# Performance work log

Measured on AMD Instinct MI355X. Metric: run time of the kernel, lower is better.

## Reference

```python
"""Hybrid decoder residual block (macaron FFN / parallel gated token mixers / macaron FFN).

Per layer:
  x = x + 1/2 * SwiGLU_1(RMSNorm(x))
  h = RMSNorm(x)
  p = h @ W_in   (single combined projection, columns partitioned among the
                  short-conv channels [B | C | v_c] and the attention heads [q | k | v])
  conv branch : y_c = W_c_out( B * causal_depthwise_conv3( C * v_c ) )
  attn branch : y_a = W_a_out( SWA-GQA with sinks, window 128, QK-RMSNorm, NoPE )
  gates       : [g_c, g_a] = sigmoid(h @ W_g + b_g)   (per-channel, one per branch)
  x = x + W_out( g_c * y_c + g_a * y_a )
  x = x + 1/2 * SwiGLU_2(RMSNorm(x))

Inputs : x (BATCH, SEQ, D_MODEL) float32 plus per-layer weights stacked on a leading DEPTH axis.
Output : (BATCH, SEQ, D_MODEL).
"""
import jax, jax.numpy as jnp
from jax import lax

D_MODEL = 1024
BATCH = 32
SEQ = 2048
DEPTH = 1

CONV_WIDTH = D_MODEL
CONV_K = 3
N_Q_HEADS = 16
N_KV_HEADS = 2
HEAD_DIM = 64
ATTN_WIDTH = N_Q_HEADS * HEAD_DIM
KV_WIDTH = N_KV_HEADS * HEAD_DIM
GROUP = N_Q_HEADS // N_KV_HEADS
WINDOW = 128
BLOCK = 128
PROJ_WIDTH = 3 * CONV_WIDTH + ATTN_WIDTH + 2 * KV_WIDTH
D_FF = 2816
FFN_RESIDUAL = 0.5
N_BRANCHES = 2
EPS = 1e-6
NEG_INF = -1e30


def rms_norm(x, w):
    xf = x.astype(jnp.float32)
    y = xf * lax.rsqrt(jnp.mean(xf * xf, axis=-1, keepdims=True) + EPS)
    return (y * w.astype(jnp.float32)).astype(x.dtype)


def swiglu(x, w_gate, w_up, w_down):
    return (jax.nn.silu(x @ w_gate) * (x @ w_up)) @ w_down


def causal_depthwise_conv(z, w):
    S = z.shape[1]
    zp = jnp.pad(z, ((0, 0), (CONV_K - 1, 0), (0, 0)))
    y = zp[:, 0:S] * w[0]
    for k in range(1, CONV_K):
        y = y + zp[:, k:k + S] * w[k]
    return y


def sliding_window_attention(q, k, v, sinks):
    B, S = q.shape[0], q.shape[1]
    nb = S // BLOCK
    qb = q.reshape(B, nb, BLOCK, N_KV_HEADS, GROUP, HEAD_DIM)
    pad = jnp.zeros((B, BLOCK, N_KV_HEADS, HEAD_DIM), k.dtype)
    kp = jnp.concatenate([pad, k], axis=1).reshape(B, nb + 1, BLOCK, N_KV_HEADS, HEAD_DIM)
    vp = jnp.concatenate([pad, v], axis=1).reshape(B, nb + 1, BLOCK, N_KV_HEADS, HEAD_DIM)
    kb = jnp.concatenate([kp[:, :-1], kp[:, 1:]], axis=2)
    vb = jnp.concatenate([vp[:, :-1], vp[:, 1:]], axis=2)
    scale = HEAD_DIM ** -0.5
    scores = jnp.einsum('bnqhgd,bnkhd->bnhgqk', qb, kb).astype(jnp.float32) * scale
    qpos = jnp.arange(BLOCK)[:, None] + BLOCK
    kpos = jnp.arange(2 * BLOCK)[None, :]
    band = (kpos <= qpos) & (qpos - kpos < WINDOW)
    not_pad = (jnp.arange(nb)[:, None, None] > 0) | (kpos[None] >= BLOCK)
    mask = band[None] & not_pad
    scores = jnp.where(mask[None, :, None, None], scores, NEG_INF)
    sink = sinks.astype(jnp.float32).reshape(N_KV_HEADS, GROUP)[None, None, :, :, None, None]
    sink = jnp.broadcast_to(sink, scores.shape[:-1] + (1,))
    probs = jax.nn.softmax(jnp.concatenate([scores, sink], axis=-1), axis=-1)[..., :-1]
    out = jnp.einsum('bnhgqk,bnkhd->bnqhgd', probs.astype(v.dtype), vb)
    return out.reshape(B, S, ATTN_WIDTH)


def setup_inputs(seed: int = 0) -> dict:
    key = jax.random.key(seed)
    ks = jax.random.split(key, 24)
    L, D = DEPTH, D_MODEL

    def w(k, shape, fan_in):
        return jax.random.normal(k, shape, jnp.float32) * fan_in ** -0.5

    def gain(k, shape):
        return 1.0 + 0.05 * jax.random.normal(k, shape, jnp.float32)

    return {
        "x": jax.random.normal(ks[0], (BATCH, SEQ, D), jnp.float32),
        "ffn1_norm": gain(ks[1], (L, D)),
        "ffn1_w_gate": w(ks[2], (L, D, D_FF), D),
        "ffn1_w_up": w(ks[3], (L, D, D_FF), D),
        "ffn1_w_down": w(ks[4], (L, D_FF, D), D_FF),
        "mix_norm": gain(ks[5], (L, D)),
        "w_in": w(ks[6], (L, D, PROJ_WIDTH), D),
        "conv_w": w(ks[7], (L, CONV_K, CONV_WIDTH), CONV_K),
        "q_norm": gain(ks[8], (L, HEAD_DIM)),
        "k_norm": gain(ks[9], (L, HEAD_DIM)),
        "sinks": 0.5 * jax.random.normal(ks[10], (L, N_Q_HEADS), jnp.float32),
        "w_conv_out": w(ks[11], (L, CONV_WIDTH, D), CONV_WIDTH),
        "w_attn_out": w(ks[12], (L, ATTN_WIDTH, D), ATTN_WIDTH),
        "w_branch_gate": w(ks[13], (L, D, N_BRANCHES * D), D),
        "b_branch_gate": 0.02 * jax.random.normal(ks[14], (L, N_BRANCHES * D), jnp.float32),
        "w_out": w(ks[15], (L, D, D), D),
        "ffn2_norm": gain(ks[16], (L, D)),
        "ffn2_w_gate": w(ks[17], (L, D, D_FF), D),
        "ffn2_w_up": w(ks[18], (L, D, D_FF), D),
        "ffn2_w_down": w(ks[19], (L, D_FF, D), D_FF),
    }


def reference(x, ffn1_norm, ffn1_w_gate, ffn1_w_up, ffn1_w_down, mix_norm, w_in, conv_w,
              q_norm, k_norm, sinks, w_conv_out, w_attn_out, w_branch_gate, b_branch_gate,
              w_out, ffn2_norm, ffn2_w_gate, ffn2_w_up, ffn2_w_down):
    B, S = x.shape[0], x.shape[1]
    for l in range(DEPTH):
        x = x + FFN_RESIDUAL * swiglu(rms_norm(x, ffn1_norm[l]), ffn1_w_gate[l], ffn1_w_up[l], ffn1_w_down[l])

        h = rms_norm(x, mix_norm[l])
        p = h @ w_in[l]
        c0 = 3 * CONV_WIDTH
        gb, gc, vc = jnp.split(p[..., :c0], 3, axis=-1)
        q = p[..., c0:c0 + ATTN_WIDTH].reshape(B, S, N_Q_HEADS, HEAD_DIM)
        k = p[..., c0 + ATTN_WIDTH:c0 + ATTN_WIDTH + KV_WIDTH].reshape(B, S, N_KV_HEADS, HEAD_DIM)
        v = p[..., c0 + ATTN_WIDTH + KV_WIDTH:].reshape(B, S, N_KV_HEADS, HEAD_DIM)

        y_conv = (gb * causal_depthwise_conv(gc * vc, conv_w[l])) @ w_conv_out[l]

        q = rms_norm(q, q_norm[l])
        k = rms_norm(k, k_norm[l])
        y_attn = sliding_window_attention(q, k, v, sinks[l]) @ w_attn_out[l]

        g = jax.nn.sigmoid(h @ w_branch_gate[l] + b_branch_gate[l]).reshape(B, S, N_BRANCHES, D_MODEL)
        merged = g[:, :, 0] * y_conv + g[:, :, 1] * y_attn
        x = x + merged @ w_out[l]

        x = x + FFN_RESIDUAL * swiglu(rms_norm(x, ffn2_norm[l]), ffn2_w_gate[l], ffn2_w_up[l], ffn2_w_down[l])
    return x
```

## Files before the change

### kernel.hip

```cpp
#include <hip/hip_runtime.h>
#include <hip/hip_cooperative_groups.h>
#include <cstdio>
#include <cstdint>
namespace cg = cooperative_groups;

#ifndef MK_N_LAUNCHES
#define MK_N_LAUNCHES 1
#endif

#define LAS __attribute__((address_space(3)))
typedef unsigned short bf16_t;
typedef short bf16x8 __attribute__((ext_vector_type(8)));
typedef float f32x4 __attribute__((ext_vector_type(4)));
typedef float f32x16 __attribute__((ext_vector_type(16)));
typedef unsigned u32x4 __attribute__((ext_vector_type(4)));
typedef unsigned u32x2 __attribute__((ext_vector_type(2)));
typedef float f32x2_t __attribute__((ext_vector_type(2)));
typedef __bf16 bf16x2_t __attribute__((ext_vector_type(2)));

constexpr int M = 65536, D = 1024, FF = 2816, SEQ = 2048;
constexpr int NP = 6400;
constexpr int PC_C = 0, PC_VC = 1024, PC_B = 2048, PC_Q = 3072, PC_K = 4096, PC_V = 4224, PC_GC = 4352, PC_GA = 5376;
constexpr float EPS = 1e-6f;
constexpr float LOG2E = 1.4426950408889634f;

constexpr size_t MiB = 1u << 20;
constexpr size_t WS_W1 = 0;
constexpr size_t WS_W2 = 11 * MiB;
constexpr size_t WS_W3 = 17 * MiB;
constexpr size_t WS_W4 = 30 * MiB;
constexpr size_t WS_W5 = 34 * MiB;
constexpr size_t WS_W6 = 36 * MiB;
constexpr size_t WS_W7 = 47 * MiB;
constexpr size_t WS_PART1 = 53 * MiB;
constexpr size_t WS_PART2 = 57 * MiB;
constexpr size_t WS_XN = 64 * MiB;
constexpr size_t WS_P = 192 * MiB;
constexpr size_t WS_X2G = WS_P;
constexpr size_t WS_H = WS_P + 128 * MiB;
constexpr size_t WS_END = WS_P + 800 * MiB;

constexpr int RING_BYTES = 131072;
constexpr int LDS_BYTES = 147456;

__device__ __forceinline__ unsigned cvtpk(float lo, float hi) { f32x2_t v = {lo, hi}; bf16x2_t b = __builtin_convertvector(v, bf16x2_t); return __builtin_bit_cast(unsigned, b); }
__device__ __forceinline__ float bflo(unsigned w) { return __uint_as_float(w << 16); }
__device__ __forceinline__ float bfhi(unsigned w) { return __uint_as_float(w & 0xffff0000u); }
__device__ __forceinline__ float sigmoidf_(float z) { return __builtin_amdgcn_rcpf(1.f + __expf(-z)); }
__device__ __forceinline__ float rstd_from_parts(const float* p) {
    const f32x4 a = ((const f32x4*)p)[0], b = ((const f32x4*)p)[1], c = ((const f32x4*)p)[2], d = ((const f32x4*)p)[3];
    const float s = (((a.x + a.y) + (a.z + a.w)) + ((b.x + b.y) + (b.z + b.w))) + (((c.x + c.y) + (c.z + c.w)) + ((d.x + d.y) + (d.z + d.w)));
    return rsqrtf(s * (1.0f / 1024.0f) + EPS);
}

namespace pg8 {
constexpr int BM = 256, BK = 64, HALF = 128, HTB = HALF * BK * 2, STAGE_BYTES = 8 * HTB, NXCD = 8, WGM = 8;
__host__ __device__ __forceinline__ int lds_byte(int r, int c) { const int st = (r >> 4) * 2 + (c >> 5), rr = r & 15, cc = c & 31, ob = rr * 64 + cc * 2; return st * 1024 + (ob ^ (((ob >> 9) & 1) << 5)); }
__host__ __device__ __forceinline__ void stage_rc(int b, int& R, int& C) { const int st = b / 1024, sb = b % 1024, swz = sb ^ (((sb >> 9) & 1) << 5); R = (st >> 1) * 16 + swz / 64; C = (st & 1) * 32 + (swz % 64) / 2; }
__host__ __device__ __forceinline__ int perm32(int rho) { const int n = rho >> 4, i = rho & 15; return 8 * (i >> 2) + 4 * n + (i & 3); }

struct Unit { int pm, pn; };
struct Gemm { const bf16_t* A; const bf16_t* Bt; int lda, N, K; };

struct StaticOrder {
    int nM, nN, nwg, G, c;
    __device__ void init(int Mr, int N, int G_, int c_) { nM = Mr / BM; nN = N / BM; nwg = nM * nN; G = G_; c = c_; }
    __device__ bool next(int i, Unit& u) const {
        const long L = (long)i * G + c; if (L >= nwg) return false;
        int wgid = (int)L; { const int q = nwg / NXCD, r = nwg % NXCD, xcd = wgid % NXCD, off = wgid / NXCD; wgid = (xcd < r ? xcd * (q + 1) : r * (q + 1) + (xcd - r) * q) + off; }
        const int nig = WGM * nN, gid = wgid / nig, fm = gid * WGM, gsz = (nM - fm) < WGM ? (nM - fm) : WGM;
        u.pm = fm + ((wgid % nig) % gsz); u.pn = (wgid % nig) / gsz; return true;
    }
};

typedef f32x4 Acc[2][2][4][2];

struct EpiSwiglu {
    static constexpr bool HAS_MID = false; static constexpr int MID_T = -1;
    bf16_t* H; const float* part;
    __device__ __forceinline__ void mid(Acc&, const Unit&, int, int, int, int) const {}
    __device__ __forceinline__ void operator()(const Acc& acc, const Unit& u, int wr, int wc, int fr, int fq) const {
        const int row0 = u.pm * BM + wr * 64 + fr, col0 = u.pn * HALF + wc * 32 + 8 * fq;
#pragma unroll
        for (int ai = 0; ai < 2; ++ai)
#pragma unroll
            for (int m = 0; m < 4; ++m) {
                const int row = row0 + ai * HALF + m * 16;
                const float rs = part ? rstd_from_parts(part + (size_t)row * 16) : 1.0f;
                float h[8];
#pragma unroll
                for (int n = 0; n < 2; ++n)
#pragma unroll
                    for (int i = 0; i < 4; ++i) { const float g = acc[ai][0][m][n][i] * rs, up = acc[ai][1][m][n][i] * rs; h[4 * n + i] = g * sigmoidf_(g) * up; }
                u32x4 w; w.x = cvtpk(h[0], h[1]); w.y = cvtpk(h[2], h[3]); w.z = cvtpk(h[4], h[5]); w.w = cvtpk(h[6], h[7]);
                *(u32x4*)(H + (size_t)row * FF + col0) = w;
            }
    }
};

struct EpiResid {
    static constexpr bool HAS_MID = false; static constexpr int MID_T = -1;
    const float* base; float* out; float alpha; bf16_t* xg; const float* gnext; float* part;
    __device__ __forceinline__ void mid(Acc&, const Unit&, int, int, int, int) const {}
    __device__ __forceinline__ void operator()(const Acc& acc, const Unit& u, int wr, int wc, int fr, int fq) const {
        const int row0 = u.pm * BM + wr * 64 + fr, col0 = u.pn * BM + wc * 32 + 8 * fq;
        f32x4 gv[2][2];
#pragma unroll
        for (int bj = 0; bj < 2; ++bj)
#pragma unroll
            for (int n = 0; n < 2; ++n) gv[bj][n] = xg ? *(const f32x4*)(gnext + col0 + bj * HALF + 4 * n) : (f32x4){0.f, 0.f, 0.f, 0.f};
#pragma unroll
        for (int ai = 0; ai < 2; ++ai)
#pragma unroll
            for (int m = 0; m < 4; ++m) {
                const int row = row0 + ai * HALF + m * 16; float ss = 0.f;
#pragma unroll
                for (int bj = 0; bj < 2; ++bj) {
                    const size_t off = (size_t)row * D + col0 + bj * HALF;
                    const f32x4 b0 = *(const f32x4*)(base + off), b1 = *(const f32x4*)(base + off + 4);
                    const f32x4 v0 = b0 + acc[ai][bj][m][0] * alpha, v1 = b1 + acc[ai][bj][m][1] * alpha;
                    *(f32x4*)(out + off) = v0; *(f32x4*)(out + off + 4) = v1;
                    ss += (v0.x * v0.x + v0.y * v0.y) + (v0.z * v0.z + v0.w * v0.w) + (v1.x * v1.x + v1.y * v1.y) + (v1.z * v1.z + v1.w * v1.w);
                    if (xg) { const f32x4 a = v0 * gv[bj][0], b = v1 * gv[bj][1]; u32x4 w; w.x = cvtpk(a.x, a.y); w.y = cvtpk(a.z, a.w); w.z = cvtpk(b.x, b.y); w.w = cvtpk(b.z, b.w); *(u32x4*)(xg + off) = w; }
                }
                if (part) { ss += __shfl_xor(ss, 16); ss += __shfl_xor(ss, 32); if (fq == 0) part[(size_t)row * 16 + u.pn * 4 + wc] = ss; }
            }
    }
};

struct EpiProj {
    static constexpr bool HAS_MID = false; static constexpr int MID_T = -1;
    bf16_t* P; const float* part; const float* bias;
    __device__ __forceinline__ void mid(Acc&, const Unit&, int, int, int, int) const {}
    __device__ __forceinline__ void operator()(const Acc& acc, const Unit& u, int wr, int wc, int fr, int fq) const {
        const int row0 = u.pm * BM + wr * 64 + fr, col0 = u.pn * BM + wc * 32 + 8 * fq; const bool gate = u.pn >= 17;
        f32x4 bv[2][2];
#pragma unroll
        for (int bj = 0; bj < 2; ++bj)
#pragma unroll
            for (int n = 0; n < 2; ++n) bv[bj][n] = gate ? *(const f32x4*)(bias + (col0 - PC_GC) + bj * HALF + 4 * n) : (f32x4){0.f, 0.f, 0.f, 0.f};
#pragma unroll
        for (int ai = 0; ai < 2; ++ai)
#pragma unroll
            for (int m = 0; m < 4; ++m) {
                const int row = row0 + ai * HALF + m * 16; const float rs = rstd_from_parts(part + (size_t)row * 16);
#pragma unroll
                for (int bj = 0; bj < 2; ++bj) {
                    f32x4 v0 = acc[ai][bj][m][0] * rs + bv[bj][0], v1 = acc[ai][bj][m][1] * rs + bv[bj][1];
                    if (gate) { v0.x = sigmoidf_(v0.x); v0.y = sigmoidf_(v0.y); v0.z = sigmoidf_(v0.z); v0.w = sigmoidf_(v0.w); v1.x = sigmoidf_(v1.x); v1.y = sigmoidf_(v1.y); v1.z = sigmoidf_(v1.z); v1.w = sigmoidf_(v1.w); }
                    u32x4 w; w.x = cvtpk(v0.x, v0.y); w.y = cvtpk(v0.z, v0.w); w.z = cvtpk(v1.x, v1.y); w.w = cvtpk(v1.z, v1.w);
                    *(u32x4*)(P + (size_t)row * NP + col0 + bj * HALF) = w;
                }
            }
    }
};

struct EpiMix {
    static constexpr bool HAS_MID = true; static constexpr int MID_T = 16;
    const bf16_t* P; bf16_t* out;
    __device__ __forceinline__ void mid(Acc& acc, const Unit& u, int wr, int wc, int fr, int fq) const {
        int row0 = u.pm * BM + wr * 64 + fr; const int col0 = u.pn * BM + wc * 32 + 8 * fq;
        asm volatile("" : "+v"(row0));
#pragma unroll
        for (int ai = 0; ai < 2; ++ai)
#pragma unroll
            for (int m = 0; m < 4; ++m) {
                const int row = row0 + ai * HALF + m * 16;
#pragma unroll
                for (int bj = 0; bj < 2; ++bj) {
                    const bf16_t* pr = P + (size_t)row * NP + col0 + bj * HALF;
                    const u32x4 gc = *(const u32x4*)(pr + PC_GC), ga = *(const u32x4*)(pr + PC_GA);
                    f32x4 r0, r1;
                    r0.x = bflo(gc.x) * __builtin_amdgcn_rcpf(fmaxf(bflo(ga.x), 1e-30f)); r0.y = bfhi(gc.x) * __builtin_amdgcn_rcpf(fmaxf(bfhi(ga.x), 1e-30f));
                    r0.z = bflo(gc.y) * __builtin_amdgcn_rcpf(fmaxf(bflo(ga.y), 1e-30f)); r0.w = bfhi(gc.y) * __builtin_amdgcn_rcpf(fmaxf(bfhi(ga.y), 1e-30f));
                    r1.x = bflo(gc.z) * __builtin_amdgcn_rcpf(fmaxf(bflo(ga.z), 1e-30f)); r1.y = bfhi(gc.z) * __builtin_amdgcn_rcpf(fmaxf(bfhi(ga.z), 1e-30f));
                    r1.z = bflo(gc.w) * __builtin_amdgcn_rcpf(fmaxf(bflo(ga.w), 1e-30f)); r1.w = bfhi(gc.w) * __builtin_amdgcn_rcpf(fmaxf(bfhi(ga.w), 1e-30f));
                    acc[ai][bj][m][0] *= r0; acc[ai][bj][m][1] *= r1;
                }
                if (m & 1) asm volatile("" ::: "memory");
            }
    }
    __device__ __forceinline__ void operator()(const Acc& acc, const Unit& u, int wr, int wc, int fr, int fq) const {
        const int row0 = u.pm * BM + wr * 64 + fr, col0 = u.pn * BM + wc * 32 + 8 * fq;
#pragma unroll
        for (int ai = 0; ai < 2; ++ai)
#pragma unroll
            for (int m = 0; m < 4; ++m) {
                const int row = row0 + ai * HALF + m * 16;
#pragma unroll
                for (int bj = 0; bj < 2; ++bj) {
                    const u32x4 ga = *(const u32x4*)(P + (size_t)row * NP + col0 + bj * HALF + PC_GA);
                    f32x4 g0, g1;
                    g0.x = fmaxf(bflo(ga.x), 1e-30f); g0.y = fmaxf(bfhi(ga.x), 1e-30f); g0.z = fmaxf(bflo(ga.y), 1e-30f); g0.w = fmaxf(bfhi(ga.y), 1e-30f);
                    g1.x = fmaxf(bflo(ga.z), 1e-30f); g1.y = fmaxf(bfhi(ga.z), 1e-30f); g1.z = fmaxf(bflo(ga.w), 1e-30f); g1.w = fmaxf(bfhi(ga.w), 1e-30f);
                    const f32x4 v0 = acc[ai][bj][m][0] * g0, v1 = acc[ai][bj][m][1] * g1;
                    u32x4 w; w.x = cvtpk(v0.x, v0.y); w.y = cvtpk(v0.z, v0.w); w.z = cvtpk(v1.x, v1.y); w.w = cvtpk(v1.z, v1.w);
                    *(u32x4*)(out + (size_t)row * D + col0 + bj * HALF) = w;
                }
            }
    }
};

template <class Epi>
__device__ __forceinline__ void gemm_phase(LAS unsigned char* lds, const Gemm g, const StaticOrder& S, const Epi& E) {
    const int tid = threadIdx.x, wid = __builtin_amdgcn_readfirstlane(tid >> 6), lane = tid & 63, wr = wid >> 2, wc = wid & 3, fr = lane & 15, fq = lane >> 4;
    const int K = g.K, nt = K / BK, lda = g.lda;
    unsigned voffA[2], voffB[2];
#pragma unroll
    for (int i = 0; i < 2; ++i) { int R, C; stage_rc(tid * 16 + i * 8192, R, C); const int Rb = (R & ~31) + perm32(R & 31);
        voffA[i] = (unsigned)(R * lda + C) * 2u; voffB[i] = (unsigned)(Rb * K + C) * 2u; }
    const size_t kstep = (size_t)(BK * 2);
    const size_t hstepA = (size_t)HALF * lda * 2, hstepB = (size_t)HALF * K * 2;
    const size_t tstepA = 2 * hstepA, tstepB = 2 * hstepB;
    const unsigned ldsw = (unsigned)wid * 1024u;
    const int aoff = lds_byte(wr * 64 + fr, fq * 8), boff = lds_byte(wc * 32 + fr, fq * 8);
#define PG8_SA(b, h) (((b) * 2 + (h)) * HTB)
#define PG8_SB(b, h) ((4 + (b) * 2 + (h)) * HTB)
#define PG8_STAGE(bufoff, gbase, voff) do { _Pragma("unroll") for (int _i = 0; _i < 2; ++_i) \
        __builtin_amdgcn_global_load_lds((const unsigned*)((const char*)(gbase) + (voff)[_i]), (LAS unsigned*)(lds + (bufoff) + ldsw + _i * 8192), 16, 0, 0); } while (0)
#define PG8_LDA(dst, b, h) do { _Pragma("unroll") for (int m = 0; m < 4; ++m) _Pragma("unroll") for (int k = 0; k < 2; ++k) dst[m][k] = *(const LAS bf16x8*)(lds + PG8_SA(b, h) + aoff + m * 2048 + k * 1024); } while (0)
#define PG8_LDB(dst, b, h) do { _Pragma("unroll") for (int n = 0; n < 2; ++n) _Pragma("unroll") for (int k = 0; k < 2; ++k) dst[n][k] = *(const LAS bf16x8*)(lds + PG8_SB(b, h) + boff + n * 2048 + k * 1024); } while (0)
#define PG8_MMA(ai, bj, At, Bt) do { __builtin_amdgcn_s_setprio(1); _Pragma("unroll") for (int m = 0; m < 4; ++m) _Pragma("unroll") for (int n = 0; n < 2; ++n) _Pragma("unroll") for (int k = 0; k < 2; ++k) \
        acc[ai][bj][m][n] = __builtin_amdgcn_mfma_f32_16x16x32_bf16(Bt[n][k], At[m][k], acc[ai][bj][m][n], 0, 0, 0); __builtin_amdgcn_s_setprio(0); } while (0)
#define PG8_WAIT_V(n) asm volatile("s_waitcnt vmcnt(" #n ")" ::: "memory")
#define PG8_WAIT_L(n) asm volatile("s_waitcnt lgkmcnt(" #n ")" ::: "memory")
#define PG8_BAR __builtin_amdgcn_s_barrier()
#define PG8_SCHED __builtin_amdgcn_sched_barrier(0)
    Unit cur, nxt; int ui = 0;
    if (!S.next(0, cur)) return;
    Acc acc;
#pragma unroll
    for (int a = 0; a < 2; ++a)
#pragma unroll
        for (int b = 0; b < 2; ++b)
#pragma unroll
            for (int m = 0; m < 4; ++m)
#pragma unroll
                for (int n = 0; n < 2; ++n) acc[a][b][m][n] = (f32x4){0.f, 0.f, 0.f, 0.f};
    bf16x8 At[4][2], B0[2][2], B1[2][2];
    const char* cA = (const char*)g.A + (size_t)cur.pm * tstepA; const char* cB = (const char*)g.Bt + (size_t)cur.pn * tstepB;
    PG8_STAGE(PG8_SB(0, 0), cB, voffB); PG8_STAGE(PG8_SB(0, 1), cB + hstepB, voffB); PG8_STAGE(PG8_SA(0, 0), cA, voffA); PG8_STAGE(PG8_SA(0, 1), cA + hstepA, voffA);
    if (wr == 1) PG8_BAR;
    PG8_WAIT_V(2); PG8_BAR;
    PG8_STAGE(PG8_SB(1, 0), cB + kstep, voffB); PG8_STAGE(PG8_SA(1, 0), cA + kstep, voffA); PG8_STAGE(PG8_SB(1, 1), cB + hstepB + kstep, voffB);
    PG8_WAIT_V(6); PG8_BAR;
    for (;;) {
        const bool has_next = S.next(ui + 1, nxt);
        const char* nA = has_next ? (const char*)g.A + (size_t)nxt.pm * tstepA : cA; const char* nB = has_next ? (const char*)g.Bt + (size_t)nxt.pn * tstepB : cB;
        for (int t = 0; t < nt; t += 2) {
            if constexpr (Epi::HAS_MID) { if (t == Epi::MID_T) { E.mid(acc, cur, wr, wc, fr, fq); PG8_SCHED; } }
            const bool last = (t == nt - 2);
            const char* a1 = cA + (size_t)(t + 1) * kstep;
            const char* a2 = last ? nA : cA + (size_t)(t + 2) * kstep; const char* b2 = last ? nB : cB + (size_t)(t + 2) * kstep;
            const char* a3 = a2 + kstep; const char* b3 = b2 + kstep;
            PG8_LDB(B0, 0, 0); PG8_LDB(B1, 0, 1); PG8_SCHED; PG8_LDA(At, 0, 0); PG8_STAGE(PG8_SA(1, 1), a1 + hstepA, voffA);
            PG8_WAIT_V(8); PG8_WAIT_L(0); PG8_BAR; PG8_MMA(0, 0, At, B0); PG8_MMA(0, 1, At, B1); PG8_BAR; PG8_SCHED;
            PG8_LDA(At, 0, 1); PG8_STAGE(PG8_SB(0, 0), b2, voffB); PG8_STAGE(PG8_SB(0, 1), b2 + hstepB, voffB); PG8_STAGE(PG8_SA(0, 0), a2, voffA);
            PG8_WAIT_V(8); PG8_WAIT_L(0); PG8_BAR; PG8_MMA(1, 0, At, B0); PG8_MMA(1, 1, At, B1); PG8_BAR; PG8_SCHED;
            PG8_LDB(B0, 1, 0); PG8_LDB(B1, 1, 1); PG8_SCHED; PG8_LDA(At, 1, 0); PG8_STAGE(PG8_SA(0, 1), a2 + hstepA, voffA);
            PG8_WAIT_V(8); PG8_WAIT_L(0); PG8_BAR; PG8_MMA(0, 0, At, B0); PG8_MMA(0, 1, At, B1); PG8_BAR; PG8_SCHED;
            PG8_LDA(At, 1, 1); PG8_STAGE(PG8_SB(1, 0), b3, voffB); PG8_STAGE(PG8_SB(1, 1), b3 + hstepB, voffB); PG8_STAGE(PG8_SA(1, 0), a3, voffA);
            PG8_WAIT_V(8); PG8_WAIT_L(0); PG8_BAR; PG8_MMA(1, 0, At, B0); PG8_MMA(1, 1, At, B1); PG8_BAR; PG8_SCHED;
        }
        if (wr == 0) PG8_BAR;
        E(acc, cur, wr, wc, fr, fq);
        if (!has_next) break;
#pragma unroll
        for (int a = 0; a < 2; ++a)
#pragma unroll
            for (int b = 0; b < 2; ++b)
#pragma unroll
                for (int m = 0; m < 4; ++m)
#pragma unroll
                    for (int n = 0; n < 2; ++n) acc[a][b][m][n] = (f32x4){0.f, 0.f, 0.f, 0.f};
        cur = nxt; cA = nA; cB = nB; ++ui;
        if (wr == 1) PG8_BAR;
    }
    PG8_WAIT_V(0);
    PG8_BAR;
#undef PG8_SA
#undef PG8_SB
#undef PG8_STAGE
#undef PG8_LDA
#undef PG8_LDB
#undef PG8_MMA
#undef PG8_WAIT_V
#undef PG8_WAIT_L
#undef PG8_BAR
#undef PG8_SCHED
}
}

__device__ __forceinline__ float wave_sum(float v) {
#pragma unroll
    for (int o = 1; o < 64; o <<= 1) v += __shfl_xor(v, o);
    return v;
}
__device__ __forceinline__ void p0_transpose_item(const float* W, int N, bf16_t* WT, int ldk, int koff, int drow0, int k0, int n0, LAS float* scr, int lane) {
#pragma unroll 8
    for (int i = 0; i < 32; ++i) { const int kk = 2 * i + (lane >> 5); scr[kk * 33 + (lane & 31)] = W[(size_t)(k0 + kk) * N + n0 + (lane & 31)]; }
    asm volatile("s_waitcnt lgkmcnt(0)" ::: "memory");
    const int c = lane & 7;
#pragma unroll
    for (int j = 0; j < 4; ++j) { const int n = (lane >> 3) + 8 * j; const LAS float* s = scr + (8 * c) * 33 + n;
        u32x4 o; o.x = cvtpk(s[0 * 33], s[1 * 33]); o.y = cvtpk(s[2 * 33], s[3 * 33]); o.z = cvtpk(s[4 * 33], s[5 * 33]); o.w = cvtpk(s[6 * 33], s[7 * 33]);
        *(u32x4*)(WT + (size_t)(drow0 + n) * ldk + koff + k0 + 8 * c) = o; }
    asm volatile("s_waitcnt lgkmcnt(0)" ::: "memory");
}

namespace att {
constexpr int KPB = 144;
constexpr int VP = 260;
constexpr int LDS_K = 0, LDS_V = 36864, LDS_WS = 70144, LDS_OST = 72192, LDS_END = 104960;
__device__ __forceinline__ int crow(int r, int hi) { return (r & 3) + 8 * (r >> 2) + 4 * hi; }

__device__ __forceinline__ void attn_unit(LAS unsigned char* lds, bf16_t* P, const float* qn_w, const float* kn_w, const float* sinks, int unit, int tid, int wid, int lane) {
    const int hk = unit & 1, n = (unit >> 1) & 15, b = unit >> 5;
    const int T0 = n * 128; const size_t rowbase = (size_t)b * SEQ;
    {
        const int kk = tid >> 1, half = tid & 1; const int kp = T0 - 128 + kk;
        u32x4 kr[4], vr[4];
        if (kp >= 0) { const bf16_t* pr = P + (rowbase + kp) * NP + PC_K + hk * 64 + half * 32;
#pragma unroll
            for (int i = 0; i < 4; ++i) { kr[i] = *(const u32x4*)(pr + 8 * i); vr[i] = *(const u32x4*)(pr + 128 + 8 * i); } }
        else {
#pragma unroll
            for (int i = 0; i < 4; ++i) { kr[i] = (u32x4){0u, 0u, 0u, 0u}; vr[i] = (u32x4){0u, 0u, 0u, 0u}; } }
        float ss = 0.f;
#pragma unroll
        for (int i = 0; i < 4; ++i)
#pragma unroll
            for (int e = 0; e < 4; ++e) { const float a = bflo(kr[i][e]), c = bfhi(kr[i][e]); ss += a * a + c * c; }
        ss += __shfl_xor(ss, 1);
        const float rs = rsqrtf(ss * (1.0f / 64.0f) + EPS);
#pragma unroll
        for (int i = 0; i < 4; ++i) {
            const f32x4 w0 = *(const f32x4*)(kn_w + half * 32 + 8 * i), w1 = *(const f32x4*)(kn_w + half * 32 + 8 * i + 4);
            u32x4 o;
            o.x = cvtpk(bflo(kr[i].x) * rs * w0.x, bfhi(kr[i].x) * rs * w0.y); o.y = cvtpk(bflo(kr[i].y) * rs * w0.z, bfhi(kr[i].y) * rs * w0.w);
            o.z = cvtpk(bflo(kr[i].z) * rs * w1.x, bfhi(kr[i].z) * rs * w1.y); o.w = cvtpk(bflo(kr[i].w) * rs * w1.z, bfhi(kr[i].w) * rs * w1.w);
            *(LAS u32x4*)(lds + LDS_K + kk * KPB + half * 64 + 16 * i) = o;
        }
#pragma unroll
        for (int i = 0; i < 4; ++i)
#pragma unroll
            for (int e = 0; e < 8; ++e) {
                const unsigned short val = (unsigned short)((vr[i][e >> 1] >> (16 * (e & 1))) & 0xffffu);
                *(LAS unsigned short*)(lds + LDS_V + ((half * 32 + 8 * i + e) * VP + kk) * 2) = val;
            }
    }
    __syncthreads();
    const int h = hk * 8 + wid, r32 = lane & 31, hi = lane >> 5;
    const float sink2 = sinks[h] * LOG2E;
    LAS float* wsf = (LAS float*)(lds + LDS_WS) + wid * 64;
    LAS bf16_t* stg = (LAS bf16_t*)(lds + LDS_OST) + wid * 2048;
    const float NEG = -1e30f;
#pragma unroll 1
    for (int j = 0; j < 4; ++j) {
        bf16_t* qp = P + (rowbase + T0 + 32 * j + r32) * NP + PC_Q + h * 64;
        u32x4 qraw[4]; float ss = 0.f;
#pragma unroll
        for (int d0 = 0; d0 < 4; ++d0) { qraw[d0] = *(const u32x4*)(qp + 16 * d0 + 8 * hi);
#pragma unroll
            for (int e = 0; e < 4; ++e) { const float a = bflo(qraw[d0][e]), c = bfhi(qraw[d0][e]); ss += a * a + c * c; } }
        ss += __shfl_xor(ss, 32);
        const float rs = rsqrtf(ss * (1.0f / 64.0f) + EPS) * (0.125f * LOG2E);
        bf16x8 qr[4];
#pragma unroll
        for (int d0 = 0; d0 < 4; ++d0) {
            const f32x4 w0 = *(const f32x4*)(qn_w + 16 * d0 + 8 * hi), w1 = *(const f32x4*)(qn_w + 16 * d0 + 8 * hi + 4);
            u32x4 o;
            o.x = cvtpk(bflo(qraw[d0].x) * rs * w0.x, bfhi(qraw[d0].x) * rs * w0.y); o.y = cvtpk(bflo(qraw[d0].y) * rs * w0.z, bfhi(qraw[d0].y) * rs * w0.w);
            o.z = cvtpk(bflo(qraw[d0].z) * rs * w1.x, bfhi(qraw[d0].z) * rs * w1.y); o.w = cvtpk(bflo(qraw[d0].w) * rs * w1.z, bfhi(qraw[d0].w) * rs * w1.w);
            qr[d0] = __builtin_bit_cast(bf16x8, o);
        }
        f32x16 S[5];
#pragma unroll
        for (int c = 0; c < 5; ++c) {
            f32x16 p;
#pragma unroll
            for (int r = 0; r < 16; ++r) p[r] = 0.f;
#pragma unroll
            for (int d0 = 0; d0 < 4; ++d0) {
                const bf16x8 kf = *(const LAS bf16x8*)(lds + LDS_K + (32 * (j + c) + r32) * KPB + (16 * d0 + 8 * hi) * 2);
                p = __builtin_amdgcn_mfma_f32_32x32x16_bf16(kf, qr[d0], p, 0, 0, 0);
            }
            S[c] = p;
        }
#pragma unroll
        for (int r = 0; r < 16; ++r) { const int kl = crow(r, hi); if (!(kl > r32)) S[0][r] = NEG; if (!(kl <= r32)) S[4][r] = NEG; }
        if (n == 0) {
#pragma unroll
            for (int c = 0; c < 5; ++c) if (j + c < 4) {
#pragma unroll
                for (int r = 0; r < 16; ++r) S[c][r] = NEG; }
        }
        float mx = sink2;
#pragma unroll
        for (int c = 0; c < 5; ++c)
#pragma unroll
            for (int r = 0; r < 16; ++r) mx = fmaxf(mx, S[c][r]);
        mx = fmaxf(mx, __shfl_xor(mx, 32));
        float l = 0.f;
#pragma unroll
        for (int c = 0; c < 5; ++c)
#pragma unroll
            for (int r = 0; r < 16; ++r) { const float p = __builtin_amdgcn_exp2f(S[c][r] - mx); S[c][r] = p; l += p; }
        l += __shfl_xor(l, 32);
        l += __builtin_amdgcn_exp2f(sink2 - mx);
        f32x16 o0, o1;
#pragma unroll
        for (int r = 0; r < 16; ++r) { o0[r] = 0.f; o1[r] = 0.f; }
#pragma unroll
        for (int c = 0; c < 5; ++c)
#pragma unroll
            for (int s = 0; s < 2; ++s) {
                u32x4 pw; pw.x = cvtpk(S[c][8 * s + 0], S[c][8 * s + 1]); pw.y = cvtpk(S[c][8 * s + 2], S[c][8 * s + 3]); pw.z = cvtpk(S[c][8 * s + 4], S[c][8 * s + 5]); pw.w = cvtpk(S[c][8 * s + 6], S[c][8 * s + 7]);
                const bf16x8 pa = __builtin_bit_cast(bf16x8, pw);
                const int kv0 = 32 * (j + c) + 16 * s + 4 * hi;
                { const LAS unsigned char* va = lds + LDS_V + (r32 * VP + kv0) * 2;
                  const u32x2 lo = *(const LAS u32x2*)va, hh = *(const LAS u32x2*)(va + 16);
                  const u32x4 vb = {lo.x, lo.y, hh.x, hh.y};
                  o0 = __builtin_amdgcn_mfma_f32_32x32x16_bf16(pa, __builtin_bit_cast(bf16x8, vb), o0, 0, 0, 0); }
                { const LAS unsigned char* va = lds + LDS_V + ((32 + r32) * VP + kv0) * 2;
                  const u32x2 lo = *(const LAS u32x2*)va, hh = *(const LAS u32x2*)(va + 16);
                  const u32x4 vb = {lo.x, lo.y, hh.x, hh.y};
                  o1 = __builtin_amdgcn_mfma_f32_32x32x16_bf16(pa, __builtin_bit_cast(bf16x8, vb), o1, 0, 0, 0); }
            }
        if (hi == 0) wsf[r32] = __builtin_amdgcn_rcpf(l);
        asm volatile("s_waitcnt lgkmcnt(0)" ::: "memory");
#pragma unroll
        for (int r = 0; r < 16; ++r) { const int orow = crow(r, hi); const float rl = wsf[orow];
            stg[orow * 64 + r32] = (bf16_t)(cvtpk(o0[r] * rl, 0.f) & 0xffffu); stg[orow * 64 + 32 + r32] = (bf16_t)(cvtpk(o1[r] * rl, 0.f) & 0xffffu); }
        asm volatile("s_waitcnt lgkmcnt(0)" ::: "memory");
#pragma unroll
        for (int i = 0; i < 4; ++i) { const int row = i * 8 + (lane >> 3), ch = lane & 7; const u32x4 v = *(const LAS u32x4*)(stg + row * 64 + ch * 8);
            *(u32x4*)(P + (rowbase + T0 + 32 * j + row) * NP + PC_Q + h * 64 + ch * 8) = v; }
        asm volatile("s_waitcnt lgkmcnt(0)" ::: "memory");
    }
    __syncthreads();
}
}

__device__ __forceinline__ void conv_pass(bf16_t* P, const float* cw, int gtid, int nthreads) {
    for (int it = gtid; it < (M / 16) * 128; it += nthreads) {
        const int c8 = (it & 127) * 8; const size_t r0 = (size_t)(it >> 7) * 16; const int t0 = (int)(r0 & (SEQ - 1));
        float w0[8], w1[8], w2[8], z1[8], z2[8];
        { const f32x4 a = *(const f32x4*)(cw + c8), b = *(const f32x4*)(cw + c8 + 4); w0[0] = a.x; w0[1] = a.y; w0[2] = a.z; w0[3] = a.w; w0[4] = b.x; w0[5] = b.y; w0[6] = b.z; w0[7] = b.w; }
        { const f32x4 a = *(const f32x4*)(cw + D + c8), b = *(const f32x4*)(cw + D + c8 + 4); w1[0] = a.x; w1[1] = a.y; w1[2] = a.z; w1[3] = a.w; w1[4] = b.x; w1[5] = b.y; w1[6] = b.z; w1[7] = b.w; }
        { const f32x4 a = *(const f32x4*)(cw + 2 * D + c8), b = *(const f32x4*)(cw + 2 * D + c8 + 4); w2[0] = a.x; w2[1] = a.y; w2[2] = a.z; w2[3] = a.w; w2[4] = b.x; w2[5] = b.y; w2[6] = b.z; w2[7] = b.w; }
        if (t0 == 0) {
#pragma unroll
            for (int e = 0; e < 8; ++e) { z1[e] = 0.f; z2[e] = 0.f; }
        } else {
            const bf16_t* pa = P + (r0 - 2) * NP + c8; const bf16_t* pb = P + (r0 - 1) * NP + c8;
            const u32x4 ca = *(const u32x4*)(pa + PC_C), va = *(const u32x4*)(pa + PC_VC), cb = *(const u32x4*)(pb + PC_C), vb = *(const u32x4*)(pb + PC_VC);
#pragma unroll
            for (int e = 0; e < 4; ++e) { z2[2 * e] = bflo(ca[e]) * bflo(va[e]); z2[2 * e + 1] = bfhi(ca[e]) * bfhi(va[e]); z1[2 * e] = bflo(cb[e]) * bflo(vb[e]); z1[2 * e + 1] = bfhi(cb[e]) * bfhi(vb[e]); }
        }
#pragma unroll 4
        for (int rr = 0; rr < 16; ++rr) {
            bf16_t* pr = P + (r0 + rr) * NP + c8;
            const u32x4 cc = *(const u32x4*)(pr + PC_C), vv = *(const u32x4*)(pr + PC_VC), bb = *(const u32x4*)(pr + PC_B);
            float z0[8], y[8];
#pragma unroll
            for (int e = 0; e < 4; ++e) { z0[2 * e] = bflo(cc[e]) * bflo(vv[e]); z0[2 * e + 1] = bfhi(cc[e]) * bfhi(vv[e]); }
#pragma unroll
            for (int e = 0; e < 8; ++e) y[e] = w0[e] * z2[e] + w1[e] * z1[e] + w2[e] * z0[e];
            u32x4 o;
#pragma unroll
            for (int e = 0; e < 4; ++e) o[e] = cvtpk(bflo(bb[e]) * y[2 * e], bfhi(bb[e]) * y[2 * e + 1]);
            *(u32x4*)(pr + PC_B) = o;
#pragma unroll
            for (int e = 0; e < 8; ++e) { z2[e] = z1[e]; z1[e] = z0[e]; }
        }
    }
}

struct Args { const float* in[20]; float* out; unsigned char* ws; int ph_lo, ph_hi; };
enum { I_X = 0, I_N1, I_WG1, I_WU1, I_WD1, I_NM, I_WIN, I_CONVW, I_QN, I_KN, I_SINK, I_WCO, I_WAO, I_WBG, I_BBG, I_WOUT, I_N2, I_WG2, I_WU2, I_WD2 };

__global__ void __launch_bounds__(512, 2) fwd(Args a) {
    extern __shared__ __attribute__((aligned(16))) unsigned char lds_raw[];
    LAS unsigned char* lds = (LAS unsigned char*)lds_raw;
    const int tid = threadIdx.x, lane = tid & 63, wave = __builtin_amdgcn_readfirstlane(tid >> 6);
    const int G = gridDim.x, bx = blockIdx.x;
    const int vcu = (G % 8 == 0) ? (bx % 8) * (G / 8) + bx / 8 : bx;
    unsigned char* ws = a.ws;
    bf16_t* W1 = (bf16_t*)(ws + WS_W1); bf16_t* W2 = (bf16_t*)(ws + WS_W2); bf16_t* W3 = (bf16_t*)(ws + WS_W3); bf16_t* W4 = (bf16_t*)(ws + WS_W4);
    bf16_t* W5 = (bf16_t*)(ws + WS_W5); bf16_t* W6 = (bf16_t*)(ws + WS_W6); bf16_t* W7 = (bf16_t*)(ws + WS_W7);
    float* PART1 = (float*)(ws + WS_PART1); float* PART2 = (float*)(ws + WS_PART2);
    bf16_t* XN = (bf16_t*)(ws + WS_XN); bf16_t* P = (bf16_t*)(ws + WS_P); bf16_t* X2G = (bf16_t*)(ws + WS_X2G); bf16_t* HB = (bf16_t*)(ws + WS_H);
    const int lo = a.ph_lo, hi = a.ph_hi;
#ifndef PH_MASK
#define PH_MASK 0x1ff
#endif
#define IN(k) (((PH_MASK >> (k)) & 1) && lo <= (k) && (k) < hi)
#if MK_N_LAUNCHES == 1
#define SEAM(k) do { if (IN(k) && IN((k) + 1)) cg::this_grid().sync(); } while (0)
#else
#define SEAM(k) do { } while (0)
#endif

    if (IN(0)) {
        LAS float* scr = (LAS float*)(lds + wave * 16384);
        const int gw = vcu * 8 + wave, NGW = G * 8;
        constexpr int NB_FF = FF / 32, IT_GU = 16 * NB_FF, IT_DN = (FF / 64) * 32, IT_IN = 16 * 136, IT_BG = 16 * 64, IT_SQ = 16 * 32;
        constexpr int NITEMS = 4 * IT_GU + 2 * IT_DN + IT_IN + IT_BG + 3 * IT_SQ;
        for (int it = gw; it < NITEMS; it += NGW) {
            int r = it;
            if (r < 4 * IT_GU) {
                const int which = r / IT_GU; r -= which * IT_GU; const int kb = r / NB_FF, nb = r % NB_FF, n0 = nb * 32;
                const float* W = a.in[which == 0 ? I_WG1 : which == 1 ? I_WU1 : which == 2 ? I_WG2 : I_WU2];
                p0_transpose_item(W, FF, (which < 2) ? W1 : W6, D, 0, 256 * (n0 >> 7) + 128 * (which & 1) + (n0 & 127), kb * 64, n0, scr, lane); continue; }
            r -= 4 * IT_GU;
            if (r < 2 * IT_DN) { const int which = r / IT_DN; r -= which * IT_DN; const int kb = r / 32, nb = r % 32;
                p0_transpose_item(a.in[which ? I_WD2 : I_WD1], D, which ? W7 : W2, FF, 0, nb * 32, kb * 64, nb * 32, scr, lane); continue; }
            r -= 2 * IT_DN;
            if (r < IT_IN) { const int kb = r / 136, nb = r % 136, n0 = nb * 32;
                const int dr = n0 < 1024 ? n0 + 2048 : (n0 < 3072 ? n0 - 1024 : n0);
                p0_transpose_item(a.in[I_WIN], 4352, W3, D, 0, dr, kb * 64, n0, scr, lane); continue; }
            r -= IT_IN;
            if (r < IT_BG) { const int kb = r / 64, nb = r % 64; p0_transpose_item(a.in[I_WBG], 2048, W3, D, 0, PC_GC + nb * 32, kb * 64, nb * 32, scr, lane); continue; }
            r -= IT_BG;
            { const int which = r / IT_SQ; r -= which * IT_SQ; const int kb = r / 32, nb = r % 32;
              if (which == 0) p0_transpose_item(a.in[I_WCO], D, W4, 2048, 0, nb * 32, kb * 64, nb * 32, scr, lane);
              else if (which == 1) p0_transpose_item(a.in[I_WAO], D, W4, 2048, 1024, nb * 32, kb * 64, nb * 32, scr, lane);
              else p0_transpose_item(a.in[I_WOUT], D, W5, D, 0, nb * 32, kb * 64, nb * 32, scr, lane); }
        }
        const float* x = a.in[I_X]; const float* g1 = a.in[I_N1];
        f32x4 gv[4];
#pragma unroll
        for (int j = 0; j < 4; ++j) gv[j] = ((const f32x4*)g1)[64 * j + lane];
        for (int m = gw; m < M; m += NGW) {
            const f32x4* xr = (const f32x4*)(x + (size_t)m * D) + lane;
            f32x4 v[4]; float s = 0.f;
#pragma unroll
            for (int j = 0; j < 4; ++j) { v[j] = xr[64 * j]; s += (v[j].x * v[j].x + v[j].y * v[j].y) + (v[j].z * v[j].z + v[j].w * v[j].w); }
            const float rstd = rsqrtf(wave_sum(s) * (1.f / D) + EPS);
            u32x2* o8 = (u32x2*)(XN + (size_t)m * D) + lane;
#pragma unroll
            for (int j = 0; j < 4; ++j) { u32x2 o; o.x = cvtpk(v[j].x * rstd * gv[j].x, v[j].y * rstd * gv[j].y); o.y = cvtpk(v[j].z * rstd * gv[j].z, v[j].w * rstd * gv[j].w); o8[64 * j] = o; }
        }
        asm volatile("s_waitcnt vmcnt(0) lgkmcnt(0)" ::: "memory"); __syncthreads();
    }
    SEAM(0);
    if (IN(1)) { pg8::Gemm g{XN, W1, D, 2 * FF, D}; pg8::StaticOrder S; S.init(M, 2 * FF, G, bx); pg8::EpiSwiglu E{HB, nullptr}; pg8::gemm_phase(lds, g, S, E); }
    SEAM(1);
    if (IN(2)) { pg8::Gemm g{HB, W2, FF, D, FF}; pg8::StaticOrder S; S.init(M, D, G, bx); pg8::EpiResid E{a.in[I_X], a.out, 0.5f, XN, a.in[I_NM], PART1}; pg8::gemm_phase(lds, g, S, E); }
    SEAM(2);
    if (IN(3)) { pg8::Gemm g{XN, W3, D, NP, D}; pg8::StaticOrder S; S.init(M, NP, G, bx); pg8::EpiProj E{P, PART1, a.in[I_BBG]}; pg8::gemm_phase(lds, g, S, E); }
    SEAM(3);
    if (IN(4)) {
        conv_pass(P, a.in[I_CONVW], vcu * 512 + tid, G * 512);
        for (int unit = vcu; unit < 1024; unit += G) att::attn_unit(lds, P, a.in[I_QN], a.in[I_KN], a.in[I_SINK], unit, tid, wave, lane);
        asm volatile("s_waitcnt vmcnt(0) lgkmcnt(0)" ::: "memory"); __syncthreads();
    }
    SEAM(4);
    if (IN(5)) { pg8::Gemm g{P + PC_B, W4, NP, D, 2048}; pg8::StaticOrder S; S.init(M, D, G, bx); pg8::EpiMix E{P, XN}; pg8::gemm_phase(lds, g, S, E); }
    SEAM(5);
    if (IN(6)) { pg8::Gemm g{XN, W5, D, D, D}; pg8::StaticOrder S; S.init(M, D, G, bx); pg8::EpiResid E{a.out, a.out, 1.0f, X2G, a.in[I_N2], PART2}; pg8::gemm_phase(lds, g, S, E); }
    SEAM(6);
    if (IN(7)) { pg8::Gemm g{X2G, W6, D, 2 * FF, D}; pg8::StaticOrder S; S.init(M, 2 * FF, G, bx); pg8::EpiSwiglu E{HB, PART2}; pg8::gemm_phase(lds, g, S, E); }
    SEAM(7);
    if (IN(8)) { pg8::Gemm g{HB, W7, FF, D, FF}; pg8::StaticOrder S; S.init(M, D, G, bx); pg8::EpiResid E{a.out, a.out, 0.5f, nullptr, nullptr, nullptr}; pg8::gemm_phase(lds, g, S, E); }
#undef IN
#undef SEAM
}

extern "C" void kernel_launch(void* const* d_in, const int* in_sizes, int n_in, void* d_out, int out_size, void* d_ws, size_t ws_size, hipStream_t stream) {
    static int grid = 0;
    if (grid == 0) {
        if (n_in != 20 || in_sizes[0] != M * D || out_size != M * D || ws_size < WS_END) { fprintf(stderr, "kernel_launch: unexpected shapes (n_in %d, in0 %d, out %d, ws %zu < %zu)\n", n_in, n_in > 0 ? in_sizes[0] : -1, out_size, ws_size, (size_t)WS_END); grid = -1; return; }
        int dev = 0, cus = 0, per_cu = 0;
        hipGetDevice(&dev); hipDeviceGetAttribute(&cus, hipDeviceAttributeMultiprocessorCount, dev);
        if (hipFuncSetAttribute((const void*)fwd, hipFuncAttributeMaxDynamicSharedMemorySize, LDS_BYTES) != hipSuccess) { fprintf(stderr, "kernel_launch: hipFuncSetAttribute failed\n"); grid = -1; return; }
        hipOccupancyMaxActiveBlocksPerMultiprocessor(&per_cu, (const void*)fwd, 512, LDS_BYTES);
        (void)hipGetLastError();
        if (per_cu < 1) per_cu = 1;
        grid = cus * 1;
        fprintf(stderr, "kernel_launch: cus %d per_cu %d grid %d\n", cus, per_cu, grid);
    }
    if (grid < 0) return;
    Args a{};
    for (int i = 0; i < 20; ++i) a.in[i] = (const float*)d_in[i];
    a.out = (float*)d_out; a.ws = (unsigned char*)d_ws;
#if MK_N_LAUNCHES == 1
    a.ph_lo = 0; a.ph_hi = 9;
    void* args[] = {&a};
    hipError_t e = hipLaunchCooperativeKernel((const void*)fwd, dim3(grid), dim3(512), args, LDS_BYTES, stream);
    if (e != hipSuccess) fprintf(stderr, "cooperative launch failed: %s (grid %d)\n", hipGetErrorString(e), grid);
#else
    for (int p = 0; p < 9; ++p) { a.ph_lo = p; a.ph_hi = p + 1; hipLaunchKernelGGL(fwd, dim3(grid), dim3(512), LDS_BYTES, stream, a); }
#endif
}
```

Baseline: 3.965 ms.

## Keep residual stream in bf16 and fold RMSNorm weights into projection weights

The residual epilogues now write the updated residual as bf16 and no longer keep a separate fp32 copy plus a gamma-scaled bf16 copy. The RMSNorm gamma vectors for the mixer and FFN2 are folded into the transposed weights during preprocessing. Per-row sum-of-squares partials are reduced across waves in LDS, so only 4 partials per row are stored instead of 16. This cuts global traffic in phases 2, 6 and 8 and in the rstd reads. In exchange the residual stream is rounded to bf16, which costs precision, and each tile epilogue gains two extra barriers.

```diff
diff --git a/kernel.hip b/kernel.hip
--- a/kernel.hip
+++ b/kernel.hip
@@ -48,9 +48,8 @@
 __device__ __forceinline__ float bfhi(unsigned w) { return __uint_as_float(w & 0xffff0000u); }
 __device__ __forceinline__ float sigmoidf_(float z) { return __builtin_amdgcn_rcpf(1.f + __expf(-z)); }
 __device__ __forceinline__ float rstd_from_parts(const float* p) {
-    const f32x4 a = ((const f32x4*)p)[0], b = ((const f32x4*)p)[1], c = ((const f32x4*)p)[2], d = ((const f32x4*)p)[3];
-    const float s = (((a.x + a.y) + (a.z + a.w)) + ((b.x + b.y) + (b.z + b.w))) + (((c.x + c.y) + (c.z + c.w)) + ((d.x + d.y) + (d.z + d.w)));
-    return rsqrtf(s * (1.0f / 1024.0f) + EPS);
+    const f32x4 a = *(const f32x4*)p;
+    return rsqrtf(((a.x + a.y) + (a.z + a.w)) * (1.0f / 1024.0f) + EPS);
 }
 
 namespace pg8 {
@@ -86,7 +85,7 @@
 #pragma unroll
             for (int m = 0; m < 4; ++m) {
                 const int row = row0 + ai * HALF + m * 16;
-                const float rs = part ? rstd_from_parts(part + (size_t)row * 16) : 1.0f;
+                const float rs = part ? rstd_from_parts(part + (size_t)row * 4) : 1.0f;
                 float h[8];
 #pragma unroll
                 for (int n = 0; n < 2; ++n)
@@ -98,17 +97,12 @@
     }
 };
 
-struct EpiResid {
+template <int MODE> struct EpiResid {
     static constexpr bool HAS_MID = false; static constexpr int MID_T = -1;
-    const float* base; float* out; float alpha; bf16_t* xg; const float* gnext; float* part;
+    const float* basef; const bf16_t* baseb; float* outf; bf16_t* outb; float alpha; float* part; LAS float* red;
     __device__ __forceinline__ void mid(Acc&, const Unit&, int, int, int, int) const {}
     __device__ __forceinline__ void operator()(const Acc& acc, const Unit& u, int wr, int wc, int fr, int fq) const {
         const int row0 = u.pm * BM + wr * 64 + fr, col0 = u.pn * BM + wc * 32 + 8 * fq;
-        f32x4 gv[2][2];
-#pragma unroll
-        for (int bj = 0; bj < 2; ++bj)
-#pragma unroll
-            for (int n = 0; n < 2; ++n) gv[bj][n] = xg ? *(const f32x4*)(gnext + col0 + bj * HALF + 4 * n) : (f32x4){0.f, 0.f, 0.f, 0.f};
 #pragma unroll
         for (int ai = 0; ai < 2; ++ai)
 #pragma unroll
@@ -117,14 +111,24 @@
 #pragma unroll
                 for (int bj = 0; bj < 2; ++bj) {
                     const size_t off = (size_t)row * D + col0 + bj * HALF;
-                    const f32x4 b0 = *(const f32x4*)(base + off), b1 = *(const f32x4*)(base + off + 4);
+                    f32x4 b0, b1;
+                    if (MODE == 0) { b0 = *(const f32x4*)(basef + off); b1 = *(const f32x4*)(basef + off + 4); }
+                    else { const u32x4 w = *(const u32x4*)(baseb + off); b0 = (f32x4){bflo(w.x), bfhi(w.x), bflo(w.y), bfhi(w.y)}; b1 = (f32x4){bflo(w.z), bfhi(w.z), bflo(w.w), bfhi(w.w)}; }
                     const f32x4 v0 = b0 + acc[ai][bj][m][0] * alpha, v1 = b1 + acc[ai][bj][m][1] * alpha;
-                    *(f32x4*)(out + off) = v0; *(f32x4*)(out + off + 4) = v1;
-                    ss += (v0.x * v0.x + v0.y * v0.y) + (v0.z * v0.z + v0.w * v0.w) + (v1.x * v1.x + v1.y * v1.y) + (v1.z * v1.z + v1.w * v1.w);
-                    if (xg) { const f32x4 a = v0 * gv[bj][0], b = v1 * gv[bj][1]; u32x4 w; w.x = cvtpk(a.x, a.y); w.y = cvtpk(a.z, a.w); w.z = cvtpk(b.x, b.y); w.w = cvtpk(b.z, b.w); *(u32x4*)(xg + off) = w; }
+                    if (MODE == 2) { *(f32x4*)(outf + off) = v0; *(f32x4*)(outf + off + 4) = v1; }
+                    else {
+                        ss += (v0.x * v0.x + v0.y * v0.y) + (v0.z * v0.z + v0.w * v0.w) + (v1.x * v1.x + v1.y * v1.y) + (v1.z * v1.z + v1.w * v1.w);
+                        u32x4 w; w.x = cvtpk(v0.x, v0.y); w.y = cvtpk(v0.z, v0.w); w.z = cvtpk(v1.x, v1.y); w.w = cvtpk(v1.z, v1.w); *(u32x4*)(outb + off) = w;
+                    }
                 }
-                if (part) { ss += __shfl_xor(ss, 16); ss += __shfl_xor(ss, 32); if (fq == 0) part[(size_t)row * 16 + u.pn * 4 + wc] = ss; }
-            }
+                if (MODE != 2) { ss += __shfl_xor(ss, 16); ss += __shfl_xor(ss, 32); if (fq == 0) red[(ai * HALF + wr * 64 + m * 16 + fr) * 4 + wc] = ss; }
+            }
+        if (MODE != 2) {
+            asm volatile("s_waitcnt lgkmcnt(0)" ::: "memory"); __builtin_amdgcn_s_barrier(); asm volatile("" ::: "memory");
+            const int t = threadIdx.x;
+            if (t < 256) { const f32x4 r = *(const LAS f32x4*)(red + t * 4); part[(size_t)(u.pm * BM + t) * 4 + u.pn] = (r.x + r.y) + (r.z + r.w); }
+            asm volatile("s_waitcnt lgkmcnt(0)" ::: "memory"); __builtin_amdgcn_s_barrier(); asm volatile("" ::: "memory");
+        }
     }
 };
 
@@ -143,7 +147,7 @@
         for (int ai = 0; ai < 2; ++ai)
 #pragma unroll
             for (int m = 0; m < 4; ++m) {
-                const int row = row0 + ai * HALF + m * 16; const float rs = rstd_from_parts(part + (size_t)row * 16);
+                const int row = row0 + ai * HALF + m * 16; const float rs = rstd_from_parts(part + (size_t)row * 4);
 #pragma unroll
                 for (int bj = 0; bj < 2; ++bj) {
                     f32x4 v0 = acc[ai][bj][m][0] * rs + bv[bj][0], v1 = acc[ai][bj][m][1] * rs + bv[bj][1];
@@ -296,9 +300,9 @@
     for (int o = 1; o < 64; o <<= 1) v += __shfl_xor(v, o);
     return v;
 }
-__device__ __forceinline__ void p0_transpose_item(const float* W, int N, bf16_t* WT, int ldk, int koff, int drow0, int k0, int n0, LAS float* scr, int lane) {
+__device__ __forceinline__ void p0_transpose_item(const float* W, int N, bf16_t* WT, int ldk, int koff, int drow0, int k0, int n0, LAS float* scr, int lane, const float* ksc = nullptr) {
 #pragma unroll 8
-    for (int i = 0; i < 32; ++i) { const int kk = 2 * i + (lane >> 5); scr[kk * 33 + (lane & 31)] = W[(size_t)(k0 + kk) * N + n0 + (lane & 31)]; }
+    for (int i = 0; i < 32; ++i) { const int kk = 2 * i + (lane >> 5); const float sc = ksc ? ksc[k0 + kk] : 1.0f; scr[kk * 33 + (lane & 31)] = W[(size_t)(k0 + kk) * N + n0 + (lane & 31)] * sc; }
     asm volatile("s_waitcnt lgkmcnt(0)" ::: "memory");
     const int c = lane & 7;
 #pragma unroll
@@ -512,16 +516,16 @@
             if (r < 4 * IT_GU) {
                 const int which = r / IT_GU; r -= which * IT_GU; const int kb = r / NB_FF, nb = r % NB_FF, n0 = nb * 32;
                 const float* W = a.in[which == 0 ? I_WG1 : which == 1 ? I_WU1 : which == 2 ? I_WG2 : I_WU2];
-                p0_transpose_item(W, FF, (which < 2) ? W1 : W6, D, 0, 256 * (n0 >> 7) + 128 * (which & 1) + (n0 & 127), kb * 64, n0, scr, lane); continue; }
+                p0_transpose_item(W, FF, (which < 2) ? W1 : W6, D, 0, 256 * (n0 >> 7) + 128 * (which & 1) + (n0 & 127), kb * 64, n0, scr, lane, (which < 2) ? nullptr : a.in[I_N2]); continue; }
             r -= 4 * IT_GU;
             if (r < 2 * IT_DN) { const int which = r / IT_DN; r -= which * IT_DN; const int kb = r / 32, nb = r % 32;
                 p0_transpose_item(a.in[which ? I_WD2 : I_WD1], D, which ? W7 : W2, FF, 0, nb * 32, kb * 64, nb * 32, scr, lane); continue; }
             r -= 2 * IT_DN;
             if (r < IT_IN) { const int kb = r / 136, nb = r % 136, n0 = nb * 32;
                 const int dr = n0 < 1024 ? n0 + 2048 : (n0 < 3072 ? n0 - 1024 : n0);
-                p0_transpose_item(a.in[I_WIN], 4352, W3, D, 0, dr, kb * 64, n0, scr, lane); continue; }
+                p0_transpose_item(a.in[I_WIN], 4352, W3, D, 0, dr, kb * 64, n0, scr, lane, a.in[I_NM]); continue; }
             r -= IT_IN;
-            if (r < IT_BG) { const int kb = r / 64, nb = r % 64; p0_transpose_item(a.in[I_WBG], 2048, W3, D, 0, PC_GC + nb * 32, kb * 64, nb * 32, scr, lane); continue; }
+            if (r < IT_BG) { const int kb = r / 64, nb = r % 64; p0_transpose_item(a.in[I_WBG], 2048, W3, D, 0, PC_GC + nb * 32, kb * 64, nb * 32, scr, lane, a.in[I_NM]); continue; }
             r -= IT_BG;
             { const int which = r / IT_SQ; r -= which * IT_SQ; const int kb = r / 32, nb = r % 32;
               if (which == 0) p0_transpose_item(a.in[I_WCO], D, W4, 2048, 0, nb * 32, kb * 64, nb * 32, scr, lane);
@@ -547,7 +551,8 @@
     SEAM(0);
     if (IN(1)) { pg8::Gemm g{XN, W1, D, 2 * FF, D}; pg8::StaticOrder S; S.init(M, 2 * FF, G, bx); pg8::EpiSwiglu E{HB, nullptr}; pg8::gemm_phase(lds, g, S, E); }
     SEAM(1);
-    if (IN(2)) { pg8::Gemm g{HB, W2, FF, D, FF}; pg8::StaticOrder S; S.init(M, D, G, bx); pg8::EpiResid E{a.in[I_X], a.out, 0.5f, XN, a.in[I_NM], PART1}; pg8::gemm_phase(lds, g, S, E); }
+    LAS float* red = (LAS float*)(lds + RING_BYTES);
+    if (IN(2)) { pg8::Gemm g{HB, W2, FF, D, FF}; pg8::StaticOrder S; S.init(M, D, G, bx); pg8::EpiResid<0> E{a.in[I_X], nullptr, nullptr, XN, 0.5f, PART1, red}; pg8::gemm_phase(lds, g, S, E); }
     SEAM(2);
     if (IN(3)) { pg8::Gemm g{XN, W3, D, NP, D}; pg8::StaticOrder S; S.init(M, NP, G, bx); pg8::EpiProj E{P, PART1, a.in[I_BBG]}; pg8::gemm_phase(lds, g, S, E); }
     SEAM(3);
@@ -557,13 +562,14 @@
         asm volatile("s_waitcnt vmcnt(0) lgkmcnt(0)" ::: "memory"); __syncthreads();
     }
     SEAM(4);
-    if (IN(5)) { pg8::Gemm g{P + PC_B, W4, NP, D, 2048}; pg8::StaticOrder S; S.init(M, D, G, bx); pg8::EpiMix E{P, XN}; pg8::gemm_phase(lds, g, S, E); }
+    bf16_t* MG = (bf16_t*)a.out;
+    if (IN(5)) { pg8::Gemm g{P + PC_B, W4, NP, D, 2048}; pg8::StaticOrder S; S.init(M, D, G, bx); pg8::EpiMix E{P, MG}; pg8::gemm_phase(lds, g, S, E); }
     SEAM(5);
-    if (IN(6)) { pg8::Gemm g{XN, W5, D, D, D}; pg8::StaticOrder S; S.init(M, D, G, bx); pg8::EpiResid E{a.out, a.out, 1.0f, X2G, a.in[I_N2], PART2}; pg8::gemm_phase(lds, g, S, E); }
+    if (IN(6)) { pg8::Gemm g{MG, W5, D, D, D}; pg8::StaticOrder S; S.init(M, D, G, bx); pg8::EpiResid<1> E{nullptr, XN, nullptr, X2G, 1.0f, PART2, red}; pg8::gemm_phase(lds, g, S, E); }
     SEAM(6);
     if (IN(7)) { pg8::Gemm g{X2G, W6, D, 2 * FF, D}; pg8::StaticOrder S; S.init(M, 2 * FF, G, bx); pg8::EpiSwiglu E{HB, PART2}; pg8::gemm_phase(lds, g, S, E); }
     SEAM(7);
-    if (IN(8)) { pg8::Gemm g{HB, W7, FF, D, FF}; pg8::StaticOrder S; S.init(M, D, G, bx); pg8::EpiResid E{a.out, a.out, 0.5f, nullptr, nullptr, nullptr}; pg8::gemm_phase(lds, g, S, E); }
+    if (IN(8)) { pg8::Gemm g{HB, W7, FF, D, FF}; pg8::StaticOrder S; S.init(M, D, G, bx); pg8::EpiResid<2> E{nullptr, X2G, a.out, nullptr, 0.5f, nullptr, red}; pg8::gemm_phase(lds, g, S, E); }
 #undef IN
 #undef SEAM
 }
```

Result: faster. 3.758 ms (-5.2%).
